# Performance work log

Hardware: AMD Instinct MI355X
Metric: run time of the kernel (lower is better)

## Reference

```python
import math
import jax
import jax.numpy as jnp
from jax import lax
import numpy as np


D_MODEL = 1024
BATCH = 2
SEQ = 16384
DEPTH = 2
DEC_BATCH = 16
DEC_SEQ = 2048

PLE_DIM = 256
D_FF = 2816
ROPE_THETA = 10000.0
NORM_EPS = 1e-6
Q_BLOCK = 128
N_BRANCH = 4
BRANCH_WIDTH = 256
NEG_BIG = -1e30

MLA_HEADS = 4
MLA_Q_RANK = 256
MLA_KV_RANK = 128
MLA_NOPE = 64
MLA_ROPE = 32
MLA_V = 64

DIFF_HEADS = 4
DIFF_HD = 32
DIFF_VD = 2 * DIFF_HD
DIFF_QK = 2 * DIFF_HEADS * DIFF_HD
DIFF_V_COLS = DIFF_HEADS * DIFF_VD

DN_HEADS = 4
DN_DK = 64
DN_DV = 64
DN_CONV = 5
DN_CHUNK = 64
DN_QKV = DN_HEADS * (2 * DN_DK + DN_DV)

DIL_GROUPS = ((128, 1), (512, 4), (2048, 16))
DIL_HEADS = 4
DIL_HD = 64
DIL_COLS = len(DIL_GROUPS) * DIL_HEADS * DIL_HD

IN_SIZES = (MLA_Q_RANK, MLA_KV_RANK, MLA_ROPE,
            DIFF_QK, DIFF_QK, DIFF_V_COLS,
            DN_QKV, DN_HEADS, DN_HEADS, DN_HEADS, DN_HEADS, DN_HEADS * DN_DV,
            DIL_COLS, DIL_COLS, DIL_COLS)
IN_COLS = sum(IN_SIZES)


def rmsnorm(x, g):
    xf = x.astype(jnp.float32)
    y = xf * lax.rsqrt(jnp.mean(xf * xf, axis=-1, keepdims=True) + NORM_EPS)
    return (y * g.astype(jnp.float32)).astype(x.dtype)


def l2norm(x):
    return x * lax.rsqrt(jnp.sum(x * x, axis=-1, keepdims=True) + NORM_EPS)


def swiglu(x, w1, w3, w2):
    return (jax.nn.silu(x @ w1) * (x @ w3)) @ w2


def rope(x):
    S, d = x.shape[1], x.shape[-1]
    inv = ROPE_THETA ** (-jnp.arange(0, d, 2, dtype=jnp.float32) / d)
    ang = jnp.arange(S, dtype=jnp.float32)[:, None] * inv[None, :]
    cos = jnp.cos(ang)[None, :, None, :]
    sin = jnp.sin(ang)[None, :, None, :]
    xf = x.astype(jnp.float32)
    x1, x2 = xf[..., : d // 2], xf[..., d // 2:]
    return jnp.concatenate([x1 * cos - x2 * sin, x2 * cos + x1 * sin], axis=-1).astype(x.dtype)


def split_cols(t, sizes):
    offs = np.cumsum(sizes)[:-1].tolist()
    return jnp.split(t, offs, axis=-1)


def softmax_attention(q, k, v, scale):
    B, S, H, dk = q.shape
    nb = S // Q_BLOCK
    qb = jnp.moveaxis(q.reshape(B, nb, Q_BLOCK, H, dk), 1, 0)

    def block(qi):
        s = jnp.einsum('bqhd,bkhd->bhqk', qi, k, preferred_element_type=jnp.float32) * scale
        p = jax.nn.softmax(s, axis=-1).astype(v.dtype)
        return jnp.einsum('bhqk,bkhe->bqhe', p, v)

    o = lax.map(block, qb)
    return jnp.moveaxis(o, 0, 1).reshape(B, S, H, v.shape[-1])


def mla_mixer(c_q, c_kv, k_r, q_norm, kv_norm, w_uq, w_ukv):
    B, S, _ = c_q.shape
    q = (rmsnorm(c_q, q_norm) @ w_uq).reshape(B, S, MLA_HEADS, MLA_NOPE + MLA_ROPE)
    q = jnp.concatenate([q[..., :MLA_NOPE], rope(q[..., MLA_NOPE:])], axis=-1)
    kv = (rmsnorm(c_kv, kv_norm) @ w_ukv).reshape(B, S, MLA_HEADS, MLA_NOPE + MLA_V)
    k_nope, v = kv[..., :MLA_NOPE], kv[..., MLA_NOPE:]
    k_rope = rope(k_r[:, :, None, :])
    k = jnp.concatenate([k_nope, jnp.broadcast_to(k_rope, (B, S, MLA_HEADS, MLA_ROPE))], axis=-1)
    o = softmax_attention(q, k, v, (MLA_NOPE + MLA_ROPE) ** -0.5)
    return o.reshape(B, S, MLA_HEADS * MLA_V)


def diff_mixer(q, k, v, lam, subln, lambda_init):
    B, S, _ = q.shape
    H, d = DIFF_HEADS, DIFF_HD
    q = rope(q.reshape(B, S, 2 * H, d)).reshape(B, S, H, 2, d)
    k = rope(k.reshape(B, S, 2 * H, d)).reshape(B, S, H, 2, d)
    v = v.reshape(B, S, H, DIFF_VD)
    lf = lam.astype(jnp.float32)
    lambda_full = jnp.exp(jnp.sum(lf[0] * lf[1])) - jnp.exp(jnp.sum(lf[2] * lf[3])) + lambda_init
    nb = S // Q_BLOCK
    qb = jnp.moveaxis(q.reshape(B, nb, Q_BLOCK, H, 2, d), 1, 0)

    def block(qi):
        s = jnp.einsum('bqhmd,bkhmd->bhmqk', qi, k, preferred_element_type=jnp.float32) * d ** -0.5
        p = jax.nn.softmax(s, axis=-1)
        a = (p[:, :, 0] - lambda_full * p[:, :, 1]).astype(v.dtype)
        return jnp.einsum('bhqk,bkhe->bqhe', a, v)

    o = jnp.moveaxis(lax.map(block, qb), 0, 1).reshape(B, S, H, DIFF_VD)
    o = rmsnorm(o, subln) * (1.0 - lambda_init)
    return o.reshape(B, S, H * DIFF_VD)


def short_conv(x, w):
    K, C = w.shape
    pad = (K - 1) // 2
    return lax.conv_general_dilated(x, w[:, None, :].astype(x.dtype), window_strides=(1,),
                                    padding=[(pad, pad)], dimension_numbers=('NWC', 'WIO', 'NWC'),
                                    feature_group_count=C)


def gated_delta_chunked(q, k, v, beta, g):
    B, S, H, dk = q.shape
    dv = v.shape[-1]
    C = DN_CHUNK
    N = S // C

    def chunks(t):
        return jnp.swapaxes(t.reshape((B, N, C) + t.shape[2:]), 2, 3)

    qc, kc, vc, bc = chunks(q), chunks(k), chunks(v), chunks(beta)
    gc = jnp.cumsum(chunks(g), axis=-1)
    idx = jnp.arange(C)
    incl = idx[:, None] >= idx[None, :]
    strict = idx[:, None] > idx[None, :]
    decay = jnp.exp(jnp.where(incl, gc[..., :, None] - gc[..., None, :], -jnp.inf))
    kb = kc * bc[..., None]
    a_mat = jnp.where(strict, jnp.einsum('bnhid,bnhjd->bnhij', kb, kc) * decay, 0.0)
    t_mat = a_mat + jnp.eye(C, dtype=a_mat.dtype)
    rhs = jnp.concatenate([vc * bc[..., None], kb * jnp.exp(gc)[..., None]], axis=-1)
    sol = lax.linalg.triangular_solve(t_mat, rhs, left_side=True, lower=True, unit_diagonal=True)
    u, w = sol[..., :dv], sol[..., dv:]
    intra = jnp.einsum('bnhid,bnhjd->bnhij', qc, kc) * decay
    q_dec = qc * jnp.exp(gc)[..., None]
    k_dec = kc * jnp.exp(gc[..., -1:] - gc)[..., None]
    g_last = jnp.exp(gc[..., -1])

    def step(state, xs):
        u_i, w_i, q_i, k_i, a_i, gl = xs
        v_new = u_i - jnp.einsum('bhcd,bhde->bhce', w_i, state)
        o_i = jnp.einsum('bhcd,bhde->bhce', q_i, state) + jnp.einsum('bhij,bhje->bhie', a_i, v_new)
        state = state * gl[..., None, None] + jnp.einsum('bhcd,bhce->bhde', k_i, v_new)
        return state, o_i

    xs = tuple(jnp.moveaxis(t, 1, 0) for t in (u, w, q_dec, k_dec, intra, g_last))
    state0 = jnp.zeros((B, H, dk, dv), jnp.float32)
    _, o = lax.scan(step, state0, xs)
    return jnp.transpose(o, (1, 0, 3, 2, 4)).reshape(B, S, H, dv)


def deltanet_mixer(qkv, a_f, b_f, a_b, b_b, z, conv_w, a_log, dt_bias, out_norm):
    B, S, _ = qkv.shape
    H = DN_HEADS
    act = jax.nn.silu(short_conv(qkv, conv_w))
    q, k, v = jnp.split(act, [H * DN_DK, 2 * H * DN_DK], axis=-1)
    q = l2norm(q.reshape(B, S, H, DN_DK).astype(jnp.float32)) * DN_DK ** -0.5
    k = l2norm(k.reshape(B, S, H, DN_DK).astype(jnp.float32))
    v = v.reshape(B, S, H, DN_DV).astype(jnp.float32)
    al = a_log.astype(jnp.float32)
    dtb = dt_bias.astype(jnp.float32)
    beta_f = jax.nn.sigmoid(b_f.astype(jnp.float32))
    g_f = -jnp.exp(al[0]) * jax.nn.softplus(a_f.astype(jnp.float32) + dtb[0])
    beta_b = jax.nn.sigmoid(b_b.astype(jnp.float32))
    g_b = -jnp.exp(al[1]) * jax.nn.softplus(a_b.astype(jnp.float32) + dtb[1])
    flip = lambda t: jnp.flip(t, axis=1)
    o_f = gated_delta_chunked(q, k, v, beta_f, g_f)
    o_b = flip(gated_delta_chunked(flip(q), flip(k), flip(v), flip(beta_b), flip(g_b)))
    o = rmsnorm(o_f + o_b, out_norm) * jax.nn.silu(z.reshape(B, S, H, DN_DV).astype(jnp.float32))
    return o.reshape(B, S, H * DN_DV).astype(qkv.dtype)


def dilated_window_attention(q, k, v, dilation, radius):
    B, S, H, d = q.shape
    L = S // dilation
    blk = radius
    nb = -(-L // blk)
    Lp = nb * blk
    Bp = B * dilation

    def by_residue(t):
        return jnp.transpose(t.reshape(B, L, dilation, H, d), (0, 2, 1, 3, 4)).reshape(Bp, L, H, d)

    qr = jnp.pad(by_residue(q), ((0, 0), (0, Lp - L), (0, 0), (0, 0))).reshape(Bp, nb, blk, H, d)

    def windows(t):
        tb = jnp.pad(by_residue(t), ((0, 0), (blk, Lp - L + blk), (0, 0), (0, 0))).reshape(Bp, nb + 2, blk, H, d)
        return jnp.concatenate([tb[:, :-2], tb[:, 1:-1], tb[:, 2:]], axis=2)

    kw, vw = windows(k), windows(v)
    s = jnp.einsum('bnqhd,bnkhd->bnhqk', qr, kw, preferred_element_type=jnp.float32) * d ** -0.5
    bi = jnp.arange(nb)[:, None, None] * blk
    t_idx = bi + jnp.arange(blk)[None, :, None]
    u_idx = bi - blk + jnp.arange(3 * blk)[None, None, :]
    valid = (jnp.abs(u_idx - t_idx) <= radius) & (u_idx >= 0) & (u_idx < L)
    s = jnp.where(valid[None, :, None], s, NEG_BIG)
    m = jnp.max(s, axis=-1, keepdims=True)
    e = jnp.exp(s - m)
    den = jnp.sum(e, axis=-1, keepdims=True)
    o = jnp.einsum('bnhqk,bnkhd->bnqhd', (e / den).astype(vw.dtype), vw)
    lse = (m + jnp.log(den))[..., 0]
    o = o.reshape(Bp, Lp, H, d)[:, :L]
    o = jnp.transpose(o.reshape(B, dilation, L, H, d), (0, 2, 1, 3, 4)).reshape(B, S, H, d)
    lse = jnp.transpose(lse, (0, 1, 3, 2)).reshape(Bp, Lp, H)[:, :L]
    lse = jnp.transpose(lse.reshape(B, dilation, L, H), (0, 2, 1, 3)).reshape(B, S, H)
    return o, lse


def dilated_mixer(q, k, v):
    B, S, _ = q.shape
    G = len(DIL_GROUPS)
    q = rope(q.reshape(B, S, G * DIL_HEADS, DIL_HD)).reshape(B, S, G, DIL_HEADS, DIL_HD)
    k = rope(k.reshape(B, S, G * DIL_HEADS, DIL_HD)).reshape(B, S, G, DIL_HEADS, DIL_HD)
    v = v.reshape(B, S, G, DIL_HEADS, DIL_HD)
    outs, lses = [], []
    for gi, (window, dilation) in enumerate(DIL_GROUPS):
        o_g, lse_g = dilated_window_attention(q[:, :, gi], k[:, :, gi], v[:, :, gi], dilation,
                                              window // (2 * dilation))
        outs.append(o_g.astype(jnp.float32))
        lses.append(lse_g)
    alpha = jax.nn.softmax(jnp.stack(lses, axis=0), axis=0)
    o = jnp.sum(alpha[..., None] * jnp.stack(outs, axis=0), axis=0)
    return o.reshape(B, S, DIL_HEADS * DIL_HD).astype(q.dtype)


def encoder_layer(x, p_l, w, li):
    x = x + 0.5 * swiglu(rmsnorm(x, w['norm_ff1']), w['ff1_w1'], w['ff1_w3'], w['ff1_w2'])
    h = rmsnorm(x, w['norm_mix'])
    (cq, ckv, kr, bq, bk, bv, cqkv, caf, cbf, cab, cbb, cz, dq, dk, dv) = split_cols(h @ w['w_in'], IN_SIZES)
# ... rest of the reference not shown
```

## Files before the change

### kernel.hip

```cpp
#include <hip/hip_runtime.h>
#include <hip/hip_cooperative_groups.h>
#include <stdint.h>
#include <stdio.h>
namespace cg = cooperative_groups;

typedef unsigned short bf16_t;
using bf16x8 = __attribute__((ext_vector_type(8))) short;
using bf16x4 = __attribute__((ext_vector_type(4))) short;
using f32x16 = __attribute__((ext_vector_type(16))) float;
using f32x4 = __attribute__((ext_vector_type(4))) float;
using u32x4 = __attribute__((ext_vector_type(4))) unsigned;
using u32x2 = __attribute__((ext_vector_type(2))) unsigned;

#define DI __device__ __forceinline__
#define MFMA32(a, b, c) __builtin_amdgcn_mfma_f32_32x32x16_bf16((a), (b), (c), 0, 0, 0)
#define MFMA16(a, b, c) __builtin_amdgcn_mfma_f32_16x16x32_bf16((a), (b), (c), 0, 0, 0)

constexpr int TG = 32768;
constexpr int NPR = 4608;
constexpr float EPS = 1e-6f;
constexpr float LOG2E = 1.4426950408889634f;
constexpr int C_CQ = 0, C_CKV = 256, C_BQ = 384, C_BK = 640, C_BV = 896, C_DNQKV = 1152, C_Z = 1920,
              C_DQ = 2176, C_DK = 2944, C_DV = 3712;
constexpr size_t MiB = 1048576;
// ... 69 lines not shown
  MatDesc d; d.map = 0; d.rowscale = nullptr;
  const size_t FF = (size_t)1024 * 2816;
  switch (id) {
    case 0: d.src = p.ff1_w1 + l * FF; d.dst = wb + W_FF1_1; d.K = 1024; d.ldsrc = 2816; d.Ndst = 2816; break;
    case 1: d.src = p.ff1_w3 + l * FF; d.dst = wb + W_FF1_3; d.K = 1024; d.ldsrc = 2816; d.Ndst = 2816; break;
    case 2: d.src = p.ff1_w2 + l * FF; d.dst = wb + W_FF1_2; d.K = 2816; d.ldsrc = 1024; d.Ndst = 1024; break;
    case 3: d.src = p.w_in + (size_t)l * 1024 * 4528; d.dst = wb + W_IN; d.K = 1024; d.ldsrc = 4528; d.Ndst = 4608; d.map = 1; break;
    case 4: d.src = p.mla_w_uq + (size_t)l * 256 * 384; d.dst = wb + W_UQ; d.K = 256; d.ldsrc = 384; d.Ndst = 384; d.map = 2; d.rowscale = p.mla_q_norm + l * 256; break;
    case 5: d.src = p.mla_w_ukv + (size_t)l * 128 * 512; d.dst = wb + W_UKV; d.K = 128; d.ldsrc = 512; d.Ndst = 512; d.rowscale = p.mla_kv_norm + l * 128; break;
    case 6: case 7: case 8: case 9:
      d.src = p.w_gate + (size_t)(l * 4 + id - 6) * 1048576; d.dst = wb + W_G + (size_t)(id - 6) * 1048576; d.K = 1024; d.ldsrc = 1024; d.Ndst = 1024; break;
    case 10: case 11: case 12: case 13:
      d.src = p.w_branch + (size_t)(l * 4 + id - 10) * 262144; d.dst = wb + W_B + (size_t)(id - 10) * 262144; d.K = 256; d.ldsrc = 1024; d.Ndst = 1024; break;
    case 14: d.src = p.w_out + (size_t)l * 1048576; d.dst = wb + W_O; d.K = 1024; d.ldsrc = 1024; d.Ndst = 1024; break;
    case 15: d.src = p.ff2_w1 + l * FF; d.dst = wb + W_FF2_1; d.K = 1024; d.ldsrc = 2816; d.Ndst = 2816; break;
    case 16: d.src = p.ff2_w3 + l * FF; d.dst = wb + W_FF2_3; d.K = 1024; d.ldsrc = 2816; d.Ndst = 2816; break;
    case 17: d.src = p.ff2_w2 + l * FF; d.dst = wb + W_FF2_2; d.K = 2816; d.ldsrc = 1024; d.Ndst = 1024; break;
    case 18: d.src = p.ple_gate + (size_t)l * 1048576; d.dst = wb + W_PG; d.K = 1024; d.ldsrc = 1024; d.Ndst = 1024; break;
    default: d.src = p.ple_proj + (size_t)l * 262144; d.dst = wb + W_PP; d.K = 256; d.ldsrc = 1024; d.Ndst = 1024; break;
  }
  return d;
}

__device__ void phase_convert(CParams& p, int l, char* lds) {
  float* T = (float*)lds;
  const int tid = threadIdx.x + opq();
  for (int id = 0; id < 20; ++id) {
    MatDesc d = get_mat(p, l, id);
    const int nkt = d.K >> 6, nnt = d.Ndst >> 6, nt_all = nkt * nnt;
    for (int t = blockIdx.x; t < nt_all; t += gridDim.x) {
      const int kt = t / nnt, nt = t % nnt;
      __syncthreads();
      {
        const int nl = tid & 63;
        const int sc = map_col(d.map, nt * 64 + nl);
#pragma unroll 4
        for (int i = 0; i < 16; ++i) {
          const int kl = (tid >> 6) + 4 * i;
          const int k = kt * 64 + kl;
          float v = 0.f;
          if (sc >= 0) v = d.src[(size_t)k * d.ldsrc + sc];
          if (d.rowscale) v *= d.rowscale[k];
          T[kl * 65 + nl] = v;
        }
      }
      __syncthreads();
      {
        const int kl = tid & 63;
#pragma unroll 4
        for (int i = 0; i < 16; ++i) {
          const int nl = (tid >> 6) + 4 * i;
          d.dst[(size_t)(nt * 64 + nl) * d.K + kt * 64 + kl] = f2bf(T[kl * 65 + nl]);
        }
      }
    }
  }
}

__device__ void phase_init(CParams& p, char* lds) {
  const size_t gtid = (size_t)blockIdx.x * 256 + threadIdx.x + opq(), gn = (size_t)gridDim.x * 256;
  {
    const size_t n4 = (size_t)TG * 1024 / 4;
    float4* dst = (float4*)p.x;
    const float4* s0 = (const float4*)p.x_in[0];
    const float4* s1 = (const float4*)p.x_in[1];
    for (size_t i = gtid; i < n4; i += gn) { dst[i] = s0[i]; dst[n4 + i] = s1[i]; }
  }
  {
    float2* t32 = (float2*)(p.ws + OFF_TAB);
    float2* t64 = (float2*)(p.ws + OFF_TAB + 2 * MiB);
    for (size_t i = gtid; i < (size_t)16384 * 48; i += gn) {
      const int pos = (int)(i / 48), f = (int)(i % 48);
      float inv;
      if (f < 16) inv = exp2f(-(float)f * (13.287712379549449f / 16.f));
      else inv = exp2f(-(float)(f - 16) * (13.287712379549449f / 32.f));
      const float ang = (float)pos * inv;
      const double xd = (double)ang;
      const double n = rint(xd * 0.15915494309189535);
      const float rf = (float)(xd - n * 6.283185307179586);
      float2 cs; cs.x = __cosf(rf); cs.y = __sinf(rf);
      if (f < 16) t32[(size_t)pos * 16 + f] = cs; else t64[(size_t)pos * 32 + (f - 16)] = cs;
    }
  }
  if (blockIdx.x == 0 && threadIdx.x < 64) ((int*)(p.ws + OFF_CNT))[threadIdx.x] = 0;
  phase_convert(p, 0, lds);
}

__device__ void phase_norm(const float* __restrict__ x, const float* __restrict__ g, bf16_t* __restrict__ dst,
                           const float* __restrict__ psrc, bf16_t* __restrict__ pdst) {
  const int tidq = threadIdx.x + opq(); const int wave = tidq >> 6, lane = tidq & 63;
  for (int r = blockIdx.x * 4 + wave; r < TG; r += gridDim.x * 4) {
    const float4* xr = (const float4*)(x + (size_t)r * 1024);
    float4 v[4];
    float ss = 0.f;
#pragma unroll
    for (int i = 0; i < 4; ++i) { v[i] = xr[lane + 64 * i]; ss += v[i].x * v[i].x + v[i].y * v[i].y + v[i].z * v[i].z + v[i].w * v[i].w; }
    ss = wave_sum(ss);
    const float rs = rsqrtf(ss * (1.f / 1024.f) + EPS);
#pragma unroll
    for (int i = 0; i < 4; ++i) {
      const float4 gg = ((const float4*)g)[lane + 64 * i];
      u32x2 o; o.x = pack2(v[i].x * rs * gg.x, v[i].y * rs * gg.y); o.y = pack2(v[i].z * rs * gg.z, v[i].w * rs * gg.w);
      ((u32x2*)(dst + (size_t)r * 1024))[lane + 64 * i] = o;
    }
    if (psrc) {
      const float4 pv = ((const float4*)(psrc + (size_t)r * 256))[lane];
      u32x2 o; o.x = pack2(pv.x, pv.y); o.y = pack2(pv.z, pv.w);
      ((u32x2*)(pdst + (size_t)r * 256))[lane] = o;
    }
  }
}

__device__ void phase_final_norm(float* __restrict__ x, const float* __restrict__ g) {
  const int tidq = threadIdx.x + opq(); const int wave = tidq >> 6, lane = tidq & 63;
  for (int r = blockIdx.x * 4 + wave; r < 2 * TG; r += gridDim.x * 4) {
    float4* xr = (float4*)(x + (size_t)r * 1024);
    float4 v[4];
    float ss = 0.f;
#pragma unroll
    for (int i = 0; i < 4; ++i) { v[i] = xr[lane + 64 * i]; ss += v[i].x * v[i].x + v[i].y * v[i].y + v[i].z * v[i].z + v[i].w * v[i].w; }
    ss = wave_sum(ss);
    const float rs = rsqrtf(ss * (1.f / 1024.f) + EPS);
#pragma unroll
    for (int i = 0; i < 4; ++i) {
      const float4 gg = ((const float4*)g)[lane + 64 * i];
      float4 o; o.x = v[i].x * rs * gg.x; o.y = v[i].y * rs * gg.y; o.z = v[i].z * rs * gg.z; o.w = v[i].w * rs * gg.w;
      xr[lane + 64 * i] = o;
    }
  }
}

template <int NI, int NB>
DI void gemm_main(f32x16 (&acc0)[2][NI], f32x16 (&acc1)[2][NI], const bf16_t* __restrict__ A, int lda,
                  const bf16_t* __restrict__ B0, const bf16_t* __restrict__ B1, int ldb, int K, char* lds) {
  const int tid = threadIdx.x + opq(), lane = tid & 63, w = tid >> 6, wm = w >> 1, wn = w & 1, l31 = lane & 31, h2 = lane >> 5;
  bf16_t* As = (bf16_t*)lds;
  bf16_t* B0s = As + 128 * 72;
  bf16_t* B1s = B0s + 64 * NI * 72;
  const int lr = tid >> 3, lc = (tid & 7) * 8;
  u32x4 ra[4], rb0[2 * NI], rb1[2 * NI];
  const bf16_t* ap = A + (size_t)lr * lda + lc;
  const bf16_t* bp0 = B0 + (size_t)lr * ldb + lc;
  const bf16_t* bp1 = (NB == 2) ? (B1 + (size_t)lr * ldb + lc) : B0;
#pragma unroll
  for (int i = 0; i < 4; ++i) ra[i] = *(const u32x4*)(ap + (size_t)(32 * i) * lda);
#pragma unroll
  for (int i = 0; i < 2 * NI; ++i) {
    rb0[i] = *(const u32x4*)(bp0 + (size_t)(32 * i) * ldb);
    if (NB == 2) rb1[i] = *(const u32x4*)(bp1 + (size_t)(32 * i) * ldb);
  }
  for (int k0 = 0; k0 < K; k0 += 64) {
    __syncthreads();
#pragma unroll
    for (int i = 0; i < 4; ++i) *(u32x4*)(As + (lr + 32 * i) * 72 + lc) = ra[i];
#pragma unroll
    for (int i = 0; i < 2 * NI; ++i) {
      *(u32x4*)(B0s + (lr + 32 * i) * 72 + lc) = rb0[i];
      if (NB == 2) *(u32x4*)(B1s + (lr + 32 * i) * 72 + lc) = rb1[i];
    }
    __syncthreads();
    if (k0 + 64 < K) {
      const int kn = k0 + 64;
#pragma unroll
      for (int i = 0; i < 4; ++i) ra[i] = *(const u32x4*)(ap + (size_t)(32 * i) * lda + kn);
#pragma unroll
      for (int i = 0; i < 2 * NI; ++i) {
        rb0[i] = *(const u32x4*)(bp0 + (size_t)(32 * i) * ldb + kn);
        if (NB == 2) rb1[i] = *(const u32x4*)(bp1 + (size_t)(32 * i) * ldb + kn);
      }
    }
#pragma unroll
    for (int ks = 0; ks < 4; ++ks) {
      bf16x8 af[2], bf0[NI], bf1[NI];
#pragma unroll
      for (int mi = 0; mi < 2; ++mi) af[mi] = *(const bf16x8*)(As + (64 * wm + 32 * mi + l31) * 72 + 16 * ks + 8 * h2);
#pragma unroll
      for (int ni = 0; ni < NI; ++ni) {
        bf0[ni] = *(const bf16x8*)(B0s + (32 * NI * wn + 32 * ni + l31) * 72 + 16 * ks + 8 * h2);
        if (NB == 2) bf1[ni] = *(const bf16x8*)(B1s + (32 * NI * wn + 32 * ni + l31) * 72 + 16 * ks + 8 * h2);
      }
#pragma unroll
      for (int mi = 0; mi < 2; ++mi)
#pragma unroll
        for (int ni = 0; ni < NI; ++ni) {
          acc0[mi][ni] = MFMA32(af[mi], bf0[ni], acc0[mi][ni]);
          if (NB == 2) acc1[mi][ni] = MFMA32(af[mi], bf1[ni], acc1[mi][ni]);
        }
    }
  }
}

template <int NI>
DI void zero_acc(f32x16 (&a)[2][NI]) {
#pragma unroll
  for (int mi = 0; mi < 2; ++mi)
#pragma unroll
    for (int ni = 0; ni < NI; ++ni)
#pragma unroll
      for (int r = 0; r < 16; ++r) a[mi][ni][r] = 0.f;
}

#define EPI_VARS const int tid = threadIdx.x + opq(), lane = tid & 63, w = tid >> 6, wm = w >> 1, wn = w & 1, l31 = lane & 31, h2 = lane >> 5; (void)tid; (void)lane; (void)w
#define EPI_BEGIN(NI_) _Pragma("unroll") for (int mi = 0; mi < 2; ++mi) _Pragma("unroll") for (int ni = 0; ni < NI_; ++ni) _Pragma("unroll") for (int r = 0; r < 16; ++r) { \
    const int row = 64 * wm + 32 * mi + crow(r, h2); const int col = 32 * NI_ * wn + 32 * ni + l31;
#define EPI_END }

DI bool xcd_tile(int iter, int MT, int NT, int& mt, int& nt) {
  const int x = blockIdx.x & 7, lb = blockIdx.x >> 3, nb = gridDim.x >> 3;
  const int full = NT >> 3, rem = NT & 7;
  const int per_full = full * MT, rem_tot = rem * MT;
  const int r0 = (rem_tot * x) >> 3, r1 = (rem_tot * (x + 1)) >> 3;
  const int j = lb + iter * nb;
  if (lb >= nb || j >= per_full + (r1 - r0)) return false;
  if (j < per_full) { mt = j / full; nt = x * full + j % full; }
  else { const int u = r0 + (j - per_full); nt = 8 * full + u / MT; mt = u % MT; }
  return true;
}

__device__ void phase_ffn_a(const bf16_t* __restrict__ Nb, const bf16_t* __restrict__ W1, const bf16_t* __restrict__ W3,
                            bf16_t* __restrict__ H, char* lds) {
  EPI_VARS;
  for (int iter = 0;; ++iter) {
    int mt, nt;
    if (!xcd_tile(iter, 256, 22, mt, nt)) break;
    f32x16 a0[2][2], a1[2][2];
    zero_acc<2>(a0); zero_acc<2>(a1);
    gemm_main<2, 2>(a0, a1, Nb + (size_t)mt * 128 * 1024, 1024, W1 + (size_t)nt * 128 * 1024, W3 + (size_t)nt * 128 * 1024, 1024, 1024, lds);
    EPI_BEGIN(2)
      H[(size_t)(mt * 128 + row) * 2816 + nt * 128 + col] = f2bf(siluf_(a0[mi][ni][r]) * a1[mi][ni][r]);
    EPI_END
  }
}

__device__ void phase_gemm_resid(const bf16_t* __restrict__ A, int K, const bf16_t* __restrict__ Bt, float* __restrict__ x,
                                 float scale, char* lds) {
  EPI_VARS;
  for (int iter = 0;; ++iter) {
    int mt, nt;
    if (!xcd_tile(iter, 256, 4, mt, nt)) break;
    f32x16 a0[2][4];
    zero_acc<4>(a0);
    gemm_main<4, 1>(a0, a0, A + (size_t)mt * 128 * K, K, Bt + (size_t)nt * 256 * K, nullptr, K, K, lds);
    EPI_BEGIN(4)
      float* xp = x + (size_t)(mt * 128 + row) * 1024 + nt * 256 + col;
      *xp = *xp + scale * a0[mi][ni][r];
    EPI_END
  }
}

__device__ void phase_ple(const bf16_t* __restrict__ Nb, const bf16_t* __restrict__ PB, const bf16_t* __restrict__ PG,
                          const bf16_t* __restrict__ PP, float* __restrict__ x, char* lds) {
  EPI_VARS;
  for (int iter = 0;; ++iter) {
    int mt, nt;
    if (!xcd_tile(iter, 256, 8, mt, nt)) break;
    f32x16 a0[2][2], a1[2][2];
    zero_acc<2>(a0); zero_acc<2>(a1);
    gemm_main<2, 1>(a0, a0, Nb + (size_t)mt * 128 * 1024, 1024, PG + (size_t)nt * 128 * 1024, nullptr, 1024, 1024, lds);
    gemm_main<2, 1>(a1, a1, PB + (size_t)mt * 128 * 256, 256, PP + (size_t)nt * 128 * 256, nullptr, 256, 256, lds);
    EPI_BEGIN(2)
      float* xp = x + (size_t)(mt * 128 + row) * 1024 + nt * 128 + col;
      *xp = *xp + sigmoidf_(a0[mi][ni][r]) * a1[mi][ni][r];
    EPI_END
  }
}

__device__ void phase_merge(const bf16_t* __restrict__ Np, const bf16_t* __restrict__ Y, const bf16_t* __restrict__ WG,
                            const bf16_t* __restrict__ WB, bf16_t* __restrict__ M, char* lds) {
  EPI_VARS;
  for (int iter = 0;; ++iter) {
    int mt, nt;
    if (!xcd_tile(iter, 256, 8, mt, nt)) break;
    f32x16 am[2][2];
    zero_acc<2>(am);
#pragma unroll 1
    for (int n = 0; n < 4; ++n) {
      unsigned sg[2][2][8];
      {
        f32x16 ag[2][2];
        zero_acc<2>(ag);
        gemm_main<2, 1>(ag, ag, Np + (size_t)mt * 128 * 1024, 1024, WG + (size_t)n * 1048576 + (size_t)nt * 128 * 1024, nullptr, 1024, 1024, lds);
#pragma unroll
        for (int mi = 0; mi < 2; ++mi)
#pragma unroll
          for (int ni = 0; ni < 2; ++ni)
#pragma unroll
            for (int r = 0; r < 8; ++r) sg[mi][ni][r] = pack2(sigmoidf_(ag[mi][ni][2 * r]), sigmoidf_(ag[mi][ni][2 * r + 1]));
      }
      f32x16 ab[2][2];
      zero_acc<2>(ab);
// ... 4 lines not shown
        for (int ni = 0; ni < 2; ++ni)
#pragma unroll
          for (int r = 0; r < 8; ++r) {
            am[mi][ni][2 * r] += __uint_as_float(sg[mi][ni][r] << 16) * ab[mi][ni][2 * r];
            am[mi][ni][2 * r + 1] += __uint_as_float(sg[mi][ni][r] & 0xffff0000u) * ab[mi][ni][2 * r + 1];
          }
    }
    EPI_BEGIN(2)
      M[(size_t)(mt * 128 + row) * 1024 + nt * 128 + col] = f2bf(am[mi][ni][r]);
    EPI_END
  }
}

DI void rope32_out(const float* c, const float2* tab, float sc, float* o) {
#pragma unroll
  for (int i = 0; i < 16; ++i) {
    const float2 cs = tab[i];
    const float a = c[i], b = c[16 + i];
    o[i] = (a * cs.x - b * cs.y) * sc;
    o[16 + i] = (b * cs.x + a * cs.y) * sc;
  }
}

__device__ void phase_proj(CParams& p, const bf16_t* __restrict__ Nb, const bf16_t* __restrict__ WIN, int S, char* lds) {
  EPI_VARS;
  bf16_t* PR = (bf16_t*)(p.ws + OFF_PR);
  float* AB = (float*)(p.ws + OFF_AB);
  const float2* t32 = (const float2*)(p.ws + OFF_TAB);
  const float2* t64 = (const float2*)(p.ws + OFF_TAB + 2 * MiB);
  float* Ct = (float*)lds;
  for (int iter = 0;; ++iter) {
    int mt, nt2;
    if (!xcd_tile(iter, 256, 18, mt, nt2)) break;
    f32x16 a0[2][4];
    zero_acc<4>(a0);
    gemm_main<4, 1>(a0, a0, Nb + (size_t)mt * 128 * 1024, 1024, WIN + (size_t)nt2 * 256 * 1024, nullptr, 1024, 1024, lds);
   for (int hv = 0; hv < 2; ++hv) {
    const int nt = 2 * nt2 + hv;
    __syncthreads();
    if (wn == hv) {
#pragma unroll
      for (int mi = 0; mi < 2; ++mi)
#pragma unroll
        for (int ni = 0; ni < 4; ++ni)
#pragma unroll
          for (int r = 0; r < 16; ++r) Ct[(64 * wm + 32 * mi + crow(r, h2)) * 132 + 32 * ni + l31] = a0[mi][ni][r];
    }
// ... 33 lines not shown
        }
        store8bf(dst + 8 * j, lo);
        store8bf(dst + 32 + 8 * j, hi);
      }
    } else {
      if (half == 0) {
        float o[32];
        rope32_out(cr, t32 + (size_t)pos * 16, 1.f, o);
#pragma unroll
        for (int j = 0; j < 4; ++j) store8bf(dst + 8 * j, o + 8 * j);
      } else {
        const float* c2 = Ct + erow * 132 + 32;
#pragma unroll
        for (int j = 0; j < 4; ++j) {
          float4 v; v.x = c2[4 * j]; v.y = c2[4 * j + 1]; v.z = c2[4 * j + 2]; v.w = c2[4 * j + 3];
          ((float4*)(AB + (size_t)tok * 16))[j] = v;
        }
      }
    }
   }
  }
}

__device__ void mla_up_tile(CParams& p, int mt, int j, int S, char* lds) {
  EPI_VARS;
  const bf16_t* PR = (const bf16_t*)(p.ws + OFF_PR);
  const bf16_t* wb = (const bf16_t*)(p.ws + OFF_WB);
  bf16_t* Qb = (bf16_t*)(p.ws + OFF_Q);
  bf16_t* Kb = (bf16_t*)(p.ws + OFF_K);
  bf16_t* Vb = (bf16_t*)(p.ws + OFF_V);
  const float2* t32 = (const float2*)(p.ws + OFF_TAB);
  float* Ct = (float*)lds;
  float* rst = (float*)(lds + 67584);
  const bool isq = j < 3;
  const int K = isq ? 256 : 128;
  const int nt = isq ? j : j - 3;
  const bf16_t* A = PR + (size_t)mt * 128 * NPR + (isq ? C_CQ : C_CKV);
  const bf16_t* B = wb + (isq ? W_UQ : W_UKV) + (size_t)nt * 128 * K;
  const int erow = tid >> 1, half = tid & 1;
  {
    const bf16_t* ar = A + (size_t)erow * NPR + half * (K / 2);
    float ss = 0.f;
    for (int c = 0; c < K / 16; ++c) {
      const u32x4 u = *(const u32x4*)(ar + 8 * c);
      const unsigned uu[4] = {u.x, u.y, u.z, u.w};
#pragma unroll
      for (int e = 0; e < 4; ++e) {
// ... 171 lines not shown
          O[t] = MFMA32(vf, pf, O[t]);
        }
      }
  }
}

DI void zeroO(f32x16 (&O)[2]) {
#pragma unroll
  for (int t = 0; t < 2; ++t)
#pragma unroll
    for (int r = 0; r < 16; ++r) O[t][r] = 0.f;
}

DI void store_o(bf16_t* dst, const f32x16 (&O)[2], int h2) {
#pragma unroll
  for (int t = 0; t < 2; ++t)
#pragma unroll
    for (int g = 0; g < 4; ++g) {
      u32x2 u; u.x = pack2(O[t][4 * g], O[t][4 * g + 1]); u.y = pack2(O[t][4 * g + 2], O[t][4 * g + 3]);
      *(u32x2*)(dst + 32 * t + 8 * g + 4 * h2) = u;
    }
}

__device__ void mla_item(CParams& p, int it, int S, char* lds) {
  const int tid = threadIdx.x + opq(), lane = tid & 63, w = tid >> 6, l31 = lane & 31, h2 = lane >> 5;
  const int lgq = (S == 2048) ? 4 : 7;
  const int qb = it & ((1 << lgq) - 1), bh = it >> lgq, h = bh & 3, b = bh >> 2;
  const int tokbase = b * S, gtok = tokbase + 128 * qb + 32 * w + l31;
  const bf16_t* Qb = (const bf16_t*)(p.ws + OFF_Q);
  const bf16_t* Kb = (const bf16_t*)(p.ws + OFF_K);
  const bf16_t* Vb = (const bf16_t*)(p.ws + OFF_V);
  bf16_t* Y = (bf16_t*)(p.ws + OFF_N);
  f32x16 O[2]; zeroO(O);
  float m = -1e30f, l = 0.f;
  flash_loop<96, false>(O, m, l, Qb + ((size_t)gtok * 4 + h) * 96, Kb + ((size_t)tokbase * 4 + h) * 96, 384,
                        Vb + ((size_t)tokbase * 4 + h) * 64, 256, S / 64, 0, 0, 0, lds);
  l += __shfl_xor(l, 32);
  const float il = 1.f / l;
#pragma unroll
  for (int t = 0; t < 2; ++t)
#pragma unroll
    for (int r = 0; r < 16; ++r) O[t][r] *= il;
  store_o(Y + (size_t)gtok * 1024 + h * 64, O, h2);
}

__device__ void diff_item(CParams& p, int layer, int it, int S, char* lds) {
  const int tid = threadIdx.x + opq(), lane = tid & 63, w = tid >> 6, l31 = lane & 31, h2 = lane >> 5;
  const int lgq = (S == 2048) ? 4 : 7;
  const int qb = it & ((1 << lgq) - 1), bh = it >> lgq, h = bh & 3, b = bh >> 2;
  const int tokbase = b * S, gtok = tokbase + 128 * qb + 32 * w + l31;
  const bf16_t* PR = (const bf16_t*)(p.ws + OFF_PR);
  bf16_t* Y = (bf16_t*)(p.ws + OFF_N);
  const float* lam = p.diff_lambda + layer * 128;
  float s1 = 0.f, s2 = 0.f;
  if (lane < 32) { s1 = lam[lane] * lam[32 + lane]; s2 = lam[64 + lane] * lam[96 + lane]; }
  s1 = wave_sum(s1); s2 = wave_sum(s2);
  const float lambda_init = layer ? 0.35550907f : 0.2f;
  const float lambda_full = expf(s1) - expf(s2) + lambda_init;
  f32x16 of[2]; zeroO(of);
  for (int mp = 0; mp < 2; ++mp) {
    f32x16 O[2]; zeroO(O);
    float m = -1e30f, l = 0.f;
    flash_loop<32, false>(O, m, l, PR + (size_t)gtok * NPR + C_BQ + (2 * h + mp) * 32,
                          PR + (size_t)tokbase * NPR + C_BK + (2 * h + mp) * 32, NPR,
                          PR + (size_t)tokbase * NPR + C_BV + h * 64, NPR, S / 64, 0, 0, 0, lds);
    l += __shfl_xor(l, 32);
    const float cf = (mp == 0 ? 1.f : -lambda_full) / l;
#pragma unroll
    for (int t = 0; t < 2; ++t)
#pragma unroll
      for (int r = 0; r < 16; ++r) of[t][r] += cf * O[t][r];
  }
  float ss = 0.f;
#pragma unroll
  for (int t = 0; t < 2; ++t)
#pragma unroll
    for (int r = 0; r < 16; ++r) ss += of[t][r] * of[t][r];
  ss += __shfl_xor(ss, 32);
  const float rs = rsqrtf(ss * (1.f / 64.f) + EPS) * (1.f - lambda_init);
  const float* sg = p.diff_subln + layer * 64;
#pragma unroll
  for (int t = 0; t < 2; ++t)
#pragma unroll
    for (int r = 0; r < 16; ++r) of[t][r] *= rs * sg[32 * t + crow(r, h2)];
  store_o(Y + (size_t)gtok * 1024 + 256 + h * 64, of, h2);
}

__device__ void dil_item(CParams& p, int it, int S, int B, char* lds) {
  const int tid = threadIdx.x + opq(), lane = tid & 63, w = tid >> 6, l31 = lane & 31, h2 = lane >> 5;
  const int lgS = (S == 2048) ? 11 : 14, lgB = (B == 16) ? 4 : 1;
  const int rq = it & ((1 << (lgS - 7)) - 1);
  int rest = it >> (lgS - 7);
  const int head = rest & 3; rest >>= 2;
  const int b = rest & (B - 1), g = rest >> lgB;
  const int lgd = 2 * g, dil = 1 << lgd;
  const int L = S >> lgd, lgnqb = lgS - lgd - 7;
  const int res = rq >> lgnqb, qb = rq & ((1 << lgnqb) - 1);
  const int tokbase = b * S;
  const int tq = 128 * qb + 32 * w + l31;
  const int gtok = tokbase + tq * dil + res;
  const bf16_t* PR = (const bf16_t*)(p.ws + OFF_PR);
  bf16_t* OD = (bf16_t*)(p.ws + OFF_OD);
  float* LSE = (float*)(p.ws + OFF_LSE);
  f32x16 O[2]; zeroO(O);
  float m = -1e30f, l = 0.f;
  const int hc = (g * 4 + head) * 64;
  flash_loop<64, true>(O, m, l, PR + (size_t)gtok * NPR + C_DQ + hc, PR + (size_t)(tokbase + res) * NPR + C_DK + hc,
                       (size_t)dil * NPR, PR + (size_t)(tokbase + res) * NPR + C_DV + hc, (size_t)dil * NPR, 4, tq,
                       128 * qb - 64, L, lds);
  l += __shfl_xor(l, 32);
  const float il = 1.f / l;
#pragma unroll
  for (int t = 0; t < 2; ++t)
#pragma unroll
    for (int r = 0; r < 16; ++r) O[t][r] *= il;
  store_o(OD + ((size_t)g * TG + gtok) * 256 + head * 64, O, h2);
  if (h2 == 0) LSE[((size_t)g * TG + gtok) * 4 + head] = m + __log2f(l);
}

constexpr size_t DN_QK_OFF = OFF_OD;
constexpr size_t DN_GC_OFF = OFF_OD + 32 * MiB;
constexpr size_t DN_UW_OFF = OFF_Q;

__device__ void dn_prep_item(CParams& p, int layer, int it, int S, char* lds) {
  const int tid = threadIdx.x + opq(), lane = tid & 63, w = tid >> 6, l15 = lane & 15, g4 = lane >> 4;
  const int NC = S / 64;
  const int ch = it % NC, bh = it / NC, h = bh & 3, b = bh >> 2;
  const int tokbase = b * S, s0 = ch * 64;
  const bf16_t* PR = (const bf16_t*)(p.ws + OFF_PR);
  const float* AB = (const float*)(p.ws + OFF_AB);
  bf16_t* QKg = (bf16_t*)(p.ws + DN_QK_OFF) + ((size_t)bh * NC + ch) * 8192;
  bf16_t* raw = (bf16_t*)lds;
  float* convw = (float*)(lds + 27200);
  float* RU = (float*)lds;
  float* RW = (float*)(lds + 16384);
  float* Am = (float*)(lds + 32768);
  bf16_t* Kimg = (bf16_t*)(lds + 50176);
  bf16_t* Qimg = (bf16_t*)(lds + 59392);
  float* gcs = (float*)(lds + 68608);
  float* betas = gcs + 128;
  const float* cw = p.dn_conv + (size_t)layer * 5 * 768;
  for (int ci = tid; ci < 68 * 24; ci += 256) {
    const int rr = ci / 24, c = ci % 24, seg = c >> 3, c8 = c & 7;
    const int s = s0 + rr - 2;
    u32x4 v = u32x4{0u, 0u, 0u, 0u};
    if (s >= 0 && s < S) v = *(const u32x4*)(PR + (size_t)(tokbase + s) * NPR + C_DNQKV + seg * 256 + h * 64 + c8 * 8);
    *(u32x4*)(raw + rr * 200 + seg * 64 + c8 * 8) = v;
  }
  for (int i = tid; i < 960; i += 256) {
    const int j = i / 192, c = i % 192;
    convw[i] = cw[j * 768 + (c >> 6) * 256 + h * 64 + (c & 63)];
  }
  if (tid < 128) {
    const int d = tid >> 6, pl = tid & 63;
    const int i = d ? 63 - pl : pl;
    const size_t tok = (size_t)tokbase + s0 + i;
    const float Aexp = expf(p.dn_a_log[layer * 8 + d * 4 + h]);
    const float a = AB[tok * 16 + d * 8 + h] + p.dn_dt_bias[layer * 8 + d * 4 + h];
    const float bb = AB[tok * 16 + d * 8 + 4 + h];
    const float sp = fmaxf(a, 0.f) + __logf(1.f + __expf(-fabsf(a)));
    float g = -Aexp * sp;
#pragma unroll
    for (int o = 1; o < 64; o <<= 1) { const float tv = __shfl_up(g, o); if (lane >= o) g += tv; }
    gcs[tid] = g;
    betas[tid] = sigmoidf_(bb);
    float* GC = (float*)(p.ws + DN_GC_OFF) + (((size_t)bh * 2 + d) * NC + ch) * 64;
    GC[pl] = g;
  }
  __syncthreads();
  const int pp = tid >> 2, cgp = tid & 3;
  float kv[16], vv[16];
  {
    float qv[16];
#pragma unroll
// ... 87 lines not shown
          part += a[0] * xs[4 * q] + a[1] * xs[4 * q + 1] + a[2] * xs[4 * q + 2] + a[3] * xs[4 * q + 3];
        }
        const float other = __int_as_float(__builtin_amdgcn_update_dpp(0, __float_as_int(part), 0xB1, 0xf, 0xf, true));
        const float xi = Rc[i * 64] - (part + other);
        const int loc = ((i >> 3) << 2) + (i & 3);
        if (((i >> 2) & 1) == 0) xs[loc] = (half == 0) ? xi : xs[loc];
        else xs[loc] = (half == 1) ? xi : xs[loc];
        if (i < 16 ? ((i & 7) == 7) : (i < 32 ? ((i & 3) == 3) : ((i & 1) == 1))) asm volatile("" ::: "memory");
      }
    }
    {
      bf16_t* UWg = (bf16_t*)(p.ws + DN_UW_OFF) + ((((size_t)bh * 2 + d) * NC + ch) * 8192);
      const float sgn = (c < 64) ? 1.f : -1.f;
      bf16_t* dst = UWg + ((c < 64) ? c : (4096 + c - 64));
#pragma unroll
      for (int loc = 0; loc < 32; ++loc) {
        const int i = (((loc >> 2) * 2 + half) << 2) + (loc & 3);
        dst[i * 64] = f2bf(sgn * xs[loc]);
      }
    }
  }
}

__device__ void dn_scan_chain(CParams& p, int it, int S, char* lds) {
  const int tid0 = threadIdx.x + opq();
  const int dir = it & 1, bh = it >> 1, h = bh & 3, b = bh >> 2;
  const int tokbase = b * S, NC = S / 64;
  bf16_t* OUT = (bf16_t*)(p.ws + (dir ? OFF_OB : OFF_OF));
  const bf16_t* QKg = (const bf16_t*)(p.ws + DN_QK_OFF) + (size_t)bh * NC * 8192;
  const bf16_t* UWg = (const bf16_t*)(p.ws + DN_UW_OFF) + (size_t)it * NC * 8192;
  const float* GCg = (const float*)(p.ws + DN_GC_OFF) + (size_t)it * NC * 64;
  bf16_t* Uimg = (bf16_t*)lds;
  bf16_t* Wn = Uimg + 4608;
  bf16_t* Qimg = Wn + 4608;
  bf16_t* Kimg = Qimg + 4608;
  bf16_t* Kt = Kimg + 4608;
  bf16_t* Iimg = Kt + 4608;
  float* gcs = (float*)(lds + 6 * 9216);
  f32x4 Sd[4];
#pragma unroll
  for (int t = 0; t < 4; ++t) Sd[t] = f32x4{0.f, 0.f, 0.f, 0.f};
  u32x4 ru[2], rw[2], rq[2], rk[2];
  float rg = 0.f;
  auto prefetch = [&](int cc_) {
    const int ch_ = dir ? (NC - 1 - cc_) : cc_;
    const int tp = tid0 + opq();
    const bf16_t* uw = UWg + (size_t)ch_ * 8192;
// ... 101 lines not shown
          OUT[((size_t)tokbase + s0 + i) * 256 + h * 64 + e_col] = f2bf(o);
          vn[rt][r] *= __expf(gc63 - gcs[pos]);
        }
      bf16x8 Bv2[2];
#pragma unroll
      for (int ks = 0; ks < 2; ++ks)
        Bv2[ks] = pack8(vn[2 * ks][0], vn[2 * ks][1], vn[2 * ks][2], vn[2 * ks][3], vn[2 * ks + 1][0], vn[2 * ks + 1][1],
                        vn[2 * ks + 1][2], vn[2 * ks + 1][3]);
      const float gl = __expf(gc63);
#pragma unroll
      for (int dt = 0; dt < 4; ++dt) {
#pragma unroll
        for (int r = 0; r < 4; ++r) Sd[dt][r] *= gl;
#pragma unroll
        for (int ks = 0; ks < 2; ++ks) {
          const bf16_t* kp = Kt + (16 * dt + l15) * 72 + 32 * ks + 4 * g4;
          Sd[dt] = MFMA16(ld2x4(kp, kp + 16), Bv2[ks], Sd[dt]);
        }
      }
    }
  }
}

__device__ void phase_combine(CParams& p, int layer, const float* __restrict__ xg) {
  const int tidq = threadIdx.x + opq(); const int wave = tidq >> 6, lane = tidq & 63;
  const bf16_t* PR = (const bf16_t*)(p.ws + OFF_PR);
  const bf16_t* OD = (const bf16_t*)(p.ws + OFF_OD);
  const float* LSE = (const float*)(p.ws + OFF_LSE);
  const bf16_t* OFb = (const bf16_t*)(p.ws + OFF_OF);
  const bf16_t* OBb = (const bf16_t*)(p.ws + OFF_OB);
  bf16_t* Y = (bf16_t*)(p.ws + OFF_N);
  bf16_t* Np = (bf16_t*)(p.ws + OFF_Q);
  const float* gmix = p.norm_mix + layer * 1024;
  const float* gdn = p.dn_out_norm + layer * 64;
  const int head = lane >> 4;
  for (int r = blockIdx.x * 4 + wave; r < TG; r += gridDim.x * 4) {
    {
      float lg[3];
#pragma unroll
      for (int g = 0; g < 3; ++g) lg[g] = LSE[((size_t)g * TG + r) * 4 + head];
      const float mx = fmaxf(lg[0], fmaxf(lg[1], lg[2]));
      float wg[3], den = 0.f;
#pragma unroll
      for (int g = 0; g < 3; ++g) { wg[g] = exp2_(lg[g] - mx); den += wg[g]; }
      const float id = 1.f / den;
      float o[4] = {0.f, 0.f, 0.f, 0.f};
#pragma unroll
// ... 113 lines not shown
#ifndef REP_GEMM
#define REP_GEMM 1
#endif
__global__ void __launch_bounds__(256, 2) mega(Params pk) {
  extern __shared__ __attribute__((aligned(16))) char lds[];
  __shared__ uint4 sh_words;
  cg::grid_group grid = cg::this_grid();
  CParams* kp = (CParams*)__builtin_amdgcn_kernarg_segment_ptr();
  if (threadIdx.x == 0) sh_words = make_uint4(0u, 0u, 0u, 0u);
  __syncthreads();
  XcdBarrier xb;
  { CParams& p = *launder(kp); xb = xcd_barrier_post((unsigned*)(p.ws + OFF_BAR), (volatile LAS unsigned*)&sh_words); }
#define s_item (((volatile int*)&sh_words)[2])
#define GSYNC() xcd_barrier(xb)
#define PP_ CParams& p = *launder(kp); const bf16_t* wb = (const bf16_t*)(p.ws + OFF_WB); bf16_t* Nb = (bf16_t*)(p.ws + OFF_N); \
            bf16_t* PRb = (bf16_t*)(p.ws + OFF_PR); bf16_t* Npb = (bf16_t*)(p.ws + OFF_Q); bf16_t* PB = (bf16_t*)(p.ws + OFF_OD); \
            float* xg = p.x + (size_t)grp * TG * 1024; (void)wb; (void)Nb; (void)PRb; (void)Npb; (void)PB; (void)xg;
  { CParams& p = *launder(kp); phase_init(p, lds); }
  grid.sync();
  for (int layer = 0; layer < 2; ++layer) {
    if (layer > 0) { CParams& p = *launder(kp); phase_convert(p, layer, lds); GSYNC(); }
    for (int grp = 0; grp < 2; ++grp) {
      const int S = grp ? 2048 : 16384, B = grp ? 16 : 2;
      { PP_ phase_norm(xg, p.norm_ff1 + layer * 1024, Nb, nullptr, nullptr); }
      GSYNC();
      for (int rep = 0; rep < REP_GEMM; ++rep) {
        { PP_ phase_ffn_a(Nb, wb + W_FF1_1, wb + W_FF1_3, PRb, lds); }
        GSYNC();
      }
      { PP_ phase_gemm_resid(PRb, 2816, wb + W_FF1_2, xg, 0.5f, lds); }
      GSYNC();
      { PP_ phase_norm(xg, p.norm_mix + layer * 1024, Nb, nullptr, nullptr); }
      GSYNC();
      for (int rep = 0; rep < REP_GEMM; ++rep) {
        { PP_ phase_proj(p, Nb, wb + W_IN, S, lds); }
        GSYNC();
      }
      {
        PP_
        int* c0 = (int*)(p.ws + OFF_CNT) + (layer * 2 + grp) * 4;
        for (;;) {
          __syncthreads();
          if (threadIdx.x == 0) s_item = atomicAdd(c0, 1);
          __syncthreads();
          const int it = s_item;
          if (it >= 2048) break;
          dn_prep_item(p, layer, it, S, lds);
        }
      }
      GSYNC();
      {
        PP_
        int* c1 = (int*)(p.ws + OFF_CNT) + (layer * 2 + grp) * 4 + 1;
// ... 24 lines not shown
          mla_up_tile(p, it / 7, it % 7, S, lds);
        }
      }
      GSYNC();
      {
        PP_
        int* c3 = (int*)(p.ws + OFF_CNT) + (layer * 2 + grp) * 4 + 3;
        for (;;) {
          __syncthreads();
          if (threadIdx.x == 0) s_item = atomicAdd(c3, 1);
          __syncthreads();
          const int it = s_item;
          if (it >= 1024) break;
          mla_item(p, it, S, lds);
        }
      }
      GSYNC();
      { PP_ phase_combine(p, layer, xg); }
      GSYNC();
      for (int rep = 0; rep < REP_GEMM; ++rep) {
        { PP_ phase_merge(Npb, Nb, wb + W_G, wb + W_B, PRb, lds); }
        GSYNC();
      }
      { PP_ phase_gemm_resid(PRb, 1024, wb + W_O, xg, 1.0f, lds); }
      GSYNC();
      { PP_ phase_norm(xg, p.norm_ff2 + layer * 1024, Nb, nullptr, nullptr); }
      GSYNC();
      for (int rep = 0; rep < REP_GEMM; ++rep) {
        { PP_ phase_ffn_a(Nb, wb + W_FF2_1, wb + W_FF2_3, PRb, lds); }
        GSYNC();
      }
      { PP_ phase_gemm_resid(PRb, 2816, wb + W_FF2_2, xg, 0.5f, lds); }
      GSYNC();
      { PP_ phase_norm(xg, p.norm_ple + layer * 1024, Nb, p.p_in[grp] + (size_t)layer * TG * 256, PB); }
      GSYNC();
      { PP_ phase_ple(Nb, PB, wb + W_PG, wb + W_PP, xg, lds); }
      GSYNC();
    }
  }
  { CParams& p = *launder(kp); phase_final_norm(p.x, p.norm_final); }
}

extern "C" void kernel_launch(void* const* d_in, const int* in_sizes, int n_in, void* d_out, int out_size, void* d_ws,
                              size_t ws_size, hipStream_t stream) {
  (void)in_sizes; (void)n_in; (void)out_size;
  Params p{};
  p.x_in[0] = (const float*)d_in[0]; p.x_in[1] = (const float*)d_in[1];
  p.p_in[0] = (const float*)d_in[2]; p.p_in[1] = (const float*)d_in[3];
  p.norm_ff1 = (const float*)d_in[4]; p.ff1_w1 = (const float*)d_in[5]; p.ff1_w3 = (const float*)d_in[6];
  p.ff1_w2 = (const float*)d_in[7]; p.norm_mix = (const float*)d_in[8]; p.w_in = (const float*)d_in[9];
  p.mla_q_norm = (const float*)d_in[10]; p.mla_kv_norm = (const float*)d_in[11]; p.mla_w_uq = (const float*)d_in[12];
  p.mla_w_ukv = (const float*)d_in[13]; p.diff_lambda = (const float*)d_in[14]; p.diff_subln = (const float*)d_in[15];
  p.dn_conv = (const float*)d_in[16]; p.dn_a_log = (const float*)d_in[17]; p.dn_dt_bias = (const float*)d_in[18];
  p.dn_out_norm = (const float*)d_in[19]; p.w_branch = (const float*)d_in[20]; p.w_gate = (const float*)d_in[21];
  p.w_out = (const float*)d_in[22]; p.norm_ff2 = (const float*)d_in[23]; p.ff2_w1 = (const float*)d_in[24];
// ... 24 lines not shown
```

Measured before the change: 20.60 ms.

## Drop input copy, tweak GEMM pipeline sync and priority, batch DeltaNet prep loads

Removes the initial copy of both input activations into the fp32 residual buffer; layer 0 now reads the norm input and the first residual directly from the original inputs. The GEMM main loop moves its barrier after the next-tile global prefetch and raises wave priority around the MFMA block. DeltaNet prep loads raw tokens and conv weights into registers before writing LDS, and most phase functions are force-inlined. Together these aim to cut redundant memory traffic and expose more load/compute overlap, at the cost of more register pressure and code size.

```diff
diff --git a/kernel.hip b/kernel.hip
--- a/kernel.hip
+++ b/kernel.hip
@@ -115,7 +115,7 @@
   return d;
 }
 
-__device__ void phase_convert(CParams& p, int l, char* lds) {
+DI void phase_convert(CParams& p, int l, char* lds) {
   float* T = (float*)lds;
   const int tid = threadIdx.x + opq();
   for (int id = 0; id < 20; ++id) {
@@ -150,15 +150,8 @@
   }
 }
 
-__device__ void phase_init(CParams& p, char* lds) {
+DI void phase_init(CParams& p, char* lds) {
   const size_t gtid = (size_t)blockIdx.x * 256 + threadIdx.x + opq(), gn = (size_t)gridDim.x * 256;
-  {
-    const size_t n4 = (size_t)TG * 1024 / 4;
-    float4* dst = (float4*)p.x;
-    const float4* s0 = (const float4*)p.x_in[0];
-    const float4* s1 = (const float4*)p.x_in[1];
-    for (size_t i = gtid; i < n4; i += gn) { dst[i] = s0[i]; dst[n4 + i] = s1[i]; }
-  }
   {
     float2* t32 = (float2*)(p.ws + OFF_TAB);
     float2* t64 = (float2*)(p.ws + OFF_TAB + 2 * MiB);
@@ -179,7 +172,7 @@
   phase_convert(p, 0, lds);
 }
 
-__device__ void phase_norm(const float* __restrict__ x, const float* __restrict__ g, bf16_t* __restrict__ dst,
+DI void phase_norm(const float* __restrict__ x, const float* __restrict__ g, bf16_t* __restrict__ dst,
                            const float* __restrict__ psrc, bf16_t* __restrict__ pdst) {
   const int tidq = threadIdx.x + opq(); const int wave = tidq >> 6, lane = tidq & 63;
   for (int r = blockIdx.x * 4 + wave; r < TG; r += gridDim.x * 4) {
@@ -204,7 +197,7 @@
   }
 }
 
-__device__ void phase_final_norm(float* __restrict__ x, const float* __restrict__ g) {
+DI void phase_final_norm(float* __restrict__ x, const float* __restrict__ g) {
   const int tidq = threadIdx.x + opq(); const int wave = tidq >> 6, lane = tidq & 63;
   for (int r = blockIdx.x * 4 + wave; r < 2 * TG; r += gridDim.x * 4) {
     float4* xr = (float4*)(x + (size_t)r * 1024);
@@ -251,7 +244,6 @@
       *(u32x4*)(B0s + (lr + 32 * i) * 72 + lc) = rb0[i];
       if (NB == 2) *(u32x4*)(B1s + (lr + 32 * i) * 72 + lc) = rb1[i];
     }
-    __syncthreads();
     if (k0 + 64 < K) {
       const int kn = k0 + 64;
 #pragma unroll
@@ -262,6 +254,8 @@
         if (NB == 2) rb1[i] = *(const u32x4*)(bp1 + (size_t)(32 * i) * ldb + kn);
       }
     }
+    __syncthreads();
+    __builtin_amdgcn_s_setprio(1);
 #pragma unroll
     for (int ks = 0; ks < 4; ++ks) {
       bf16x8 af[2], bf0[NI], bf1[NI];
@@ -280,6 +274,7 @@
           if (NB == 2) acc1[mi][ni] = MFMA32(af[mi], bf1[ni], acc1[mi][ni]);
         }
     }
+    __builtin_amdgcn_s_setprio(0);
   }
 }
 
@@ -310,7 +305,7 @@
   return true;
 }
 
-__device__ void phase_ffn_a(const bf16_t* __restrict__ Nb, const bf16_t* __restrict__ W1, const bf16_t* __restrict__ W3,
+DI void phase_ffn_a(const bf16_t* __restrict__ Nb, const bf16_t* __restrict__ W1, const bf16_t* __restrict__ W3,
                             bf16_t* __restrict__ H, char* lds) {
   EPI_VARS;
   for (int iter = 0;; ++iter) {
@@ -325,7 +320,7 @@
   }
 }
 
-__device__ void phase_gemm_resid(const bf16_t* __restrict__ A, int K, const bf16_t* __restrict__ Bt, float* __restrict__ x,
+DI void phase_gemm_resid(const bf16_t* __restrict__ A, int K, const bf16_t* __restrict__ Bt, const float* xsrc, float* x,
                                  float scale, char* lds) {
   EPI_VARS;
   for (int iter = 0;; ++iter) {
@@ -335,13 +330,13 @@
     zero_acc<4>(a0);
     gemm_main<4, 1>(a0, a0, A + (size_t)mt * 128 * K, K, Bt + (size_t)nt * 256 * K, nullptr, K, K, lds);
     EPI_BEGIN(4)
-      float* xp = x + (size_t)(mt * 128 + row) * 1024 + nt * 256 + col;
-      *xp = *xp + scale * a0[mi][ni][r];
+      const size_t off = (size_t)(mt * 128 + row) * 1024 + nt * 256 + col;
+      x[off] = xsrc[off] + scale * a0[mi][ni][r];
     EPI_END
   }
 }
 
-__device__ void phase_ple(const bf16_t* __restrict__ Nb, const bf16_t* __restrict__ PB, const bf16_t* __restrict__ PG,
+DI void phase_ple(const bf16_t* __restrict__ Nb, const bf16_t* __restrict__ PB, const bf16_t* __restrict__ PG,
                           const bf16_t* __restrict__ PP, float* __restrict__ x, char* lds) {
   EPI_VARS;
   for (int iter = 0;; ++iter) {
@@ -358,7 +353,7 @@
   }
 }
 
-__device__ void phase_merge(const bf16_t* __restrict__ Np, const bf16_t* __restrict__ Y, const bf16_t* __restrict__ WG,
+DI void phase_merge(const bf16_t* __restrict__ Np, const bf16_t* __restrict__ Y, const bf16_t* __restrict__ WG,
                             const bf16_t* __restrict__ WB, bf16_t* __restrict__ M, char* lds) {
   EPI_VARS;
   for (int iter = 0;; ++iter) {
@@ -409,7 +404,7 @@
   }
 }
 
-__device__ void phase_proj(CParams& p, const bf16_t* __restrict__ Nb, const bf16_t* __restrict__ WIN, int S, char* lds) {
+DI void phase_proj(CParams& p, const bf16_t* __restrict__ Nb, const bf16_t* __restrict__ WIN, int S, char* lds) {
   EPI_VARS;
   bf16_t* PR = (bf16_t*)(p.ws + OFF_PR);
   float* AB = (float*)(p.ws + OFF_AB);
@@ -489,7 +484,7 @@
   }
 }
 
-__device__ void mla_up_tile(CParams& p, int mt, int j, int S, char* lds) {
+DI void mla_up_tile(CParams& p, int mt, int j, int S, char* lds) {
   EPI_VARS;
   const bf16_t* PR = (const bf16_t*)(p.ws + OFF_PR);
   const bf16_t* wb = (const bf16_t*)(p.ws + OFF_WB);
@@ -707,7 +702,7 @@
     }
 }
 
-__device__ void mla_item(CParams& p, int it, int S, char* lds) {
+DI void mla_item(CParams& p, int it, int S, char* lds) {
   const int tid = threadIdx.x + opq(), lane = tid & 63, w = tid >> 6, l31 = lane & 31, h2 = lane >> 5;
   const int lgq = (S == 2048) ? 4 : 7;
   const int qb = it & ((1 << lgq) - 1), bh = it >> lgq, h = bh & 3, b = bh >> 2;
@@ -729,7 +724,7 @@
   store_o(Y + (size_t)gtok * 1024 + h * 64, O, h2);
 }
 
-__device__ void diff_item(CParams& p, int layer, int it, int S, char* lds) {
+DI void diff_item(CParams& p, int layer, int it, int S, char* lds) {
   const int tid = threadIdx.x + opq(), lane = tid & 63, w = tid >> 6, l31 = lane & 31, h2 = lane >> 5;
   const int lgq = (S == 2048) ? 4 : 7;
   const int qb = it & ((1 << lgq) - 1), bh = it >> lgq, h = bh & 3, b = bh >> 2;
@@ -771,7 +766,7 @@
   store_o(Y + (size_t)gtok * 1024 + 256 + h * 64, of, h2);
 }
 
-__device__ void dil_item(CParams& p, int it, int S, int B, char* lds) {
+DI void dil_item(CParams& p, int it, int S, int B, char* lds) {
   const int tid = threadIdx.x + opq(), lane = tid & 63, w = tid >> 6, l31 = lane & 31, h2 = lane >> 5;
   const int lgS = (S == 2048) ? 11 : 14, lgB = (B == 16) ? 4 : 1;
   const int rq = it & ((1 << (lgS - 7)) - 1);
@@ -807,7 +802,7 @@
 constexpr size_t DN_GC_OFF = OFF_OD + 32 * MiB;
 constexpr size_t DN_UW_OFF = OFF_Q;
 
-__device__ void dn_prep_item(CParams& p, int layer, int it, int S, char* lds) {
+DI void dn_prep_item(CParams& p, int layer, int it, int S, char* lds) {
   const int tid = threadIdx.x + opq(), lane = tid & 63, w = tid >> 6, l15 = lane & 15, g4 = lane >> 4;
   const int NC = S / 64;
   const int ch = it % NC, bh = it / NC, h = bh & 3, b = bh >> 2;
@@ -825,16 +820,32 @@
   float* gcs = (float*)(lds + 68608);
   float* betas = gcs + 128;
   const float* cw = p.dn_conv + (size_t)layer * 5 * 768;
-  for (int ci = tid; ci < 68 * 24; ci += 256) {
-    const int rr = ci / 24, c = ci % 24, seg = c >> 3, c8 = c & 7;
-    const int s = s0 + rr - 2;
-    u32x4 v = u32x4{0u, 0u, 0u, 0u};
-    if (s >= 0 && s < S) v = *(const u32x4*)(PR + (size_t)(tokbase + s) * NPR + C_DNQKV + seg * 256 + h * 64 + c8 * 8);
-    *(u32x4*)(raw + rr * 200 + seg * 64 + c8 * 8) = v;
-  }
-  for (int i = tid; i < 960; i += 256) {
-    const int j = i / 192, c = i % 192;
-    convw[i] = cw[j * 768 + (c >> 6) * 256 + h * 64 + (c & 63)];
+  {
+    u32x4 rawreg[7];
+    float cwr[4];
+#pragma unroll
+    for (int k = 0; k < 7; ++k) {
+      const int ci = tid + 256 * k;
+      const int rr = ci / 24, c = ci % 24, seg = c >> 3, c8 = c & 7;
+      const int s = s0 + rr - 2;
+      rawreg[k] = u32x4{0u, 0u, 0u, 0u};
+      if (ci < 68 * 24 && s >= 0 && s < S)
+        rawreg[k] = *(const u32x4*)(PR + (size_t)(tokbase + s) * NPR + C_DNQKV + seg * 256 + h * 64 + c8 * 8);
+    }
+#pragma unroll
+    for (int k = 0; k < 4; ++k) {
+      const int i = tid + 256 * k;
+      cwr[k] = 0.f;
+      if (i < 960) { const int j = i / 192, c = i % 192; cwr[k] = cw[j * 768 + (c >> 6) * 256 + h * 64 + (c & 63)]; }
+    }
+#pragma unroll
+    for (int k = 0; k < 7; ++k) {
+      const int ci = tid + 256 * k;
+      const int rr = ci / 24, c = ci % 24, seg = c >> 3, c8 = c & 7;
+      if (ci < 68 * 24) *(u32x4*)(raw + rr * 200 + seg * 64 + c8 * 8) = rawreg[k];
+    }
+#pragma unroll
+    for (int k = 0; k < 4; ++k) { const int i = tid + 256 * k; if (i < 960) convw[i] = cwr[k]; }
   }
   if (tid < 128) {
     const int d = tid >> 6, pl = tid & 63;
@@ -968,7 +979,7 @@
   }
 }
 
-__device__ void dn_scan_chain(CParams& p, int it, int S, char* lds) {
+DI void dn_scan_chain(CParams& p, int it, int S, char* lds) {
   const int tid0 = threadIdx.x + opq();
   const int dir = it & 1, bh = it >> 1, h = bh & 3, b = bh >> 2;
   const int tokbase = b * S, NC = S / 64;
@@ -1116,7 +1127,7 @@
   }
 }
 
-__device__ void phase_combine(CParams& p, int layer, const float* __restrict__ xg) {
+DI void phase_combine(CParams& p, int layer, const float* __restrict__ xg) {
   const int tidq = threadIdx.x + opq(); const int wave = tidq >> 6, lane = tidq & 63;
   const bf16_t* PR = (const bf16_t*)(p.ws + OFF_PR);
   const bf16_t* OD = (const bf16_t*)(p.ws + OFF_OD);
@@ -1276,13 +1287,15 @@
     if (layer > 0) { CParams& p = *launder(kp); phase_convert(p, layer, lds); GSYNC(); }
     for (int grp = 0; grp < 2; ++grp) {
       const int S = grp ? 2048 : 16384, B = grp ? 16 : 2;
-      { PP_ phase_norm(xg, p.norm_ff1 + layer * 1024, Nb, nullptr, nullptr); }
+      const float* xsrc0 = nullptr;
+      { CParams& p = *launder(kp); xsrc0 = layer == 0 ? p.x_in[grp] : p.x + (size_t)grp * TG * 1024; }
+      { PP_ phase_norm(xsrc0, p.norm_ff1 + layer * 1024, Nb, nullptr, nullptr); }
       GSYNC();
       for (int rep = 0; rep < REP_GEMM; ++rep) {
         { PP_ phase_ffn_a(Nb, wb + W_FF1_1, wb + W_FF1_3, PRb, lds); }
         GSYNC();
       }
-      { PP_ phase_gemm_resid(PRb, 2816, wb + W_FF1_2, xg, 0.5f, lds); }
+      { PP_ phase_gemm_resid(PRb, 2816, wb + W_FF1_2, xsrc0, xg, 0.5f, lds); }
       GSYNC();
       { PP_ phase_norm(xg, p.norm_mix + layer * 1024, Nb, nullptr, nullptr); }
       GSYNC();
@@ -1353,7 +1366,7 @@
         { PP_ phase_merge(Npb, Nb, wb + W_G, wb + W_B, PRb, lds); }
         GSYNC();
       }
-      { PP_ phase_gemm_resid(PRb, 1024, wb + W_O, xg, 1.0f, lds); }
+      { PP_ phase_gemm_resid(PRb, 1024, wb + W_O, xg, xg, 1.0f, lds); }
       GSYNC();
       { PP_ phase_norm(xg, p.norm_ff2 + layer * 1024, Nb, nullptr, nullptr); }
       GSYNC();
@@ -1361,7 +1374,7 @@
         { PP_ phase_ffn_a(Nb, wb + W_FF2_1, wb + W_FF2_3, PRb, lds); }
         GSYNC();
       }
-      { PP_ phase_gemm_resid(PRb, 2816, wb + W_FF2_2, xg, 0.5f, lds); }
+      { PP_ phase_gemm_resid(PRb, 2816, wb + W_FF2_2, xg, xg, 0.5f, lds); }
       GSYNC();
       { PP_ phase_norm(xg, p.norm_ple + layer * 1024, Nb, p.p_in[grp] + (size_t)layer * TG * 256, PB); }
       GSYNC();
```

Measured after the change: 20.44 ms. No clear change (-0.8%).
